# Performance work log

Measured on AMD Instinct MI355X. Metric: run time of the kernel, lower is better.

## Reference

```python
import jax, jax.numpy as jnp
from jax import lax

D_MODEL = 2048
BATCH = 4
SEQ = 2048
DEPTH = 2
DEC_BATCH = 128
DEC_SEQ = 4
PAST_LEN = 16384

HGRN_WIDTH = D_MODEL // 2
HGRN_HEAD_DIM = 128
HGRN_HEADS = HGRN_WIDTH // HGRN_HEAD_DIM
HGRN_CHUNK = 64
POOL_WIDTH = D_MODEL - HGRN_WIDTH
POOL_WINDOWS = (2, 4, 8, 16)
POOL_GROUPS = len(POOL_WINDOWS)
POOL_GROUP_DIM = POOL_WIDTH // POOL_GROUPS
POOL_BUF = max(POOL_WINDOWS) - 1
IN_PROJ_WIDTH = 4 * HGRN_WIDTH + POOL_WIDTH
PEER_HEADS = 8
PEER_N_KEYS = 128
PEER_N_EXPERTS = PEER_N_KEYS ** 2
PEER_TOPK = 16
PEER_QUERY_DIM = 256
PEER_HALF = PEER_QUERY_DIM // 2
PEER_BLOCK = 128
N_MOD = 6
EPS = 1e-6


def rmsnorm(x, g):
    xf = x.astype(jnp.float32)
    y = xf * lax.rsqrt(jnp.mean(xf * xf, axis=-1, keepdims=True) + EPS)
    return (y * g.astype(jnp.float32)).astype(x.dtype)


def modulate(x, shift, scale):
    return x * (1 + scale[:, None]) + shift[:, None]


def hgrn2_chunked(q, k, v, log_f, s0, chunk):
    dt = v.dtype
    B, T, H, DK = q.shape
    DV = v.shape[-1]
    n = -(-T // chunk)
    pad = n * chunk - T

    def prep(a):
        a = jnp.pad(a.astype(jnp.float32), ((0, 0), (0, pad), (0, 0), (0, 0)))
        return a.reshape(B, n, chunk, H, a.shape[-1]).swapaxes(0, 1)

    mask = jnp.tril(jnp.ones((chunk, chunk), dtype=bool))[None, :, :, None, None]

    def step(S, inp):
        qc, kc, vc, gc = inp
        G = jnp.cumsum(gc, axis=1)
        o_inter = jnp.einsum('bthk,bhkv->bthv', qc * jnp.exp(G), S)
        diff = G[:, :, None] - G[:, None, :]
        decay = jnp.exp(jnp.where(mask, diff, -jnp.inf))
        A = jnp.einsum('bthk,bshk,btshk->bths', qc, kc, decay)
        o_intra = jnp.einsum('bths,bshv->bthv', A, vc)
        g_end = G[:, -1]
        k_dec = kc * jnp.exp(g_end[:, None] - G)
        S_new = jnp.exp(g_end)[..., None] * S + jnp.einsum('bshk,bshv->bhkv', k_dec, vc)
        return S_new, o_inter + o_intra

    S_fin, o = lax.scan(step, s0.astype(jnp.float32), (prep(q), prep(k), prep(v), prep(log_f)))
    o = o.swapaxes(0, 1).reshape(B, n * chunk, H, DV)[:, :T]
    return o.astype(dt), S_fin.astype(s0.dtype)


def multiscale_pool(v, buf, start_pos):
    B, T, W = v.shape
    full = jnp.concatenate([buf.astype(v.dtype), v], axis=1)
    cs = jnp.pad(jnp.cumsum(full.astype(jnp.float32), axis=1), ((0, 0), (1, 0), (0, 0)))
    pos = start_pos + jnp.arange(T, dtype=jnp.int32)
    vf = v.astype(jnp.float32)
    outs = []
    for gi, w in enumerate(POOL_WINDOWS):
        sl = slice(gi * POOL_GROUP_DIM, (gi + 1) * POOL_GROUP_DIM)
        hi = cs[:, POOL_BUF + 1:POOL_BUF + 1 + T, sl]
        lo = cs[:, POOL_BUF + 1 - w:POOL_BUF + 1 - w + T, sl]
        cnt = jnp.minimum(w, pos + 1).astype(jnp.float32)
        outs.append((hi - lo) / cnt[None, :, None] - vf[..., sl])
    pooled = jnp.stack(outs, axis=2)
    return pooled, full[:, -POOL_BUF:]


def peer_ffn(h, wq, keys, u_tab, v_tab):
    B, T, D = h.shape
    N = B * T
    xt = h.reshape(N, D)
    qry = (xt @ wq).reshape(N, PEER_HEADS, 2, PEER_HALF).astype(jnp.float32)
    qry = qry * lax.rsqrt(jnp.mean(qry * qry, axis=-1, keepdims=True) + EPS)
    scores = jnp.einsum('nhpd,hpkd->nhpk', qry, keys.astype(jnp.float32))
    s1, i1 = lax.top_k(scores[:, :, 0], PEER_TOPK)
    s2, i2 = lax.top_k(scores[:, :, 1], PEER_TOPK)
    cand = (s1[..., :, None] + s2[..., None, :]).reshape(N, PEER_HEADS, PEER_TOPK * PEER_TOPK)
    cidx = (i1[..., :, None] * PEER_N_KEYS + i2[..., None, :]).reshape(N, PEER_HEADS, PEER_TOPK * PEER_TOPK)
    top_s, top_pos = lax.top_k(cand, PEER_TOPK)
    eidx = jnp.take_along_axis(cidx, top_pos, axis=-1)
    gate = jax.nn.softmax(top_s, axis=-1).astype(h.dtype)
    nb = -(-N // PEER_BLOCK)
    pad = nb * PEER_BLOCK - N
    xb = jnp.pad(xt, ((0, pad), (0, 0))).reshape(nb, PEER_BLOCK, D)
    eb = jnp.pad(eidx, ((0, pad), (0, 0), (0, 0))).reshape(nb, PEER_BLOCK, PEER_HEADS, PEER_TOPK)
    gb = jnp.pad(gate, ((0, pad), (0, 0), (0, 0))).reshape(nb, PEER_BLOCK, PEER_HEADS, PEER_TOPK)

    def block(args):
        xs, es, gs = args
        u = u_tab[es]
        a = jax.nn.gelu(jnp.einsum('bd,bhkd->bhk', xs, u), approximate=False) * gs
        return jnp.einsum('bhk,bhkd->bd', a, v_tab[es])

    out = lax.map(block, (xb, eb, gb)).reshape(nb * PEER_BLOCK, D)[:N]
    return out.reshape(B, T, D)


def hybrid_layer(x, c, hgrn_state, pool_buf, start_pos, lb, w_ada, b_ada, norm1_g, norm2_g,
                 w_in, w_out, hgrn_norm_g, pool_w, pool_b, pool_scale,
                 peer_wq, peer_keys, peer_u, peer_v):
    B, T, D = x.shape
    mod = jax.nn.silu(c) @ w_ada + b_ada
    sh1, sc1, g1, sh2, sc2, g2 = jnp.split(mod, N_MOD, axis=-1)
    h = modulate(rmsnorm(x, norm1_g), sh1, sc1)
    z = h @ w_in
    zq, zf, zi, zg, zp = jnp.split(
        z, [HGRN_WIDTH, 2 * HGRN_WIDTH, 3 * HGRN_WIDTH, 4 * HGRN_WIDTH], axis=-1)

    def heads(a):
        return a.reshape(B, T, HGRN_HEADS, HGRN_HEAD_DIM)

    q = jax.nn.silu(heads(zq))
    zf32 = heads(zf).astype(jnp.float32)
    lbh = lb.reshape(HGRN_HEADS, HGRN_HEAD_DIM).astype(jnp.float32)
    log_f = jnp.logaddexp(jnp.log(lbh), jnp.log1p(-lbh) + jax.nn.log_sigmoid(zf32))
    k = (1 - lbh) * jax.nn.sigmoid(-zf32)
    o, new_state = hgrn2_chunked(q, k, heads(zi), log_f, hgrn_state, min(HGRN_CHUNK, T))
    o_a = (rmsnorm(o, hgrn_norm_g) * jax.nn.silu(heads(zg))).reshape(B, T, HGRN_WIDTH)

    pooled, new_buf = multiscale_pool(zp, pool_buf, start_pos)
    pooled = pooled.astype(x.dtype)
    o_b = (jnp.einsum('btgi,gio->btgo', pooled, pool_w)
           + pool_b.reshape(POOL_GROUPS, POOL_GROUP_DIM)) * pool_scale.reshape(POOL_GROUPS, POOL_GROUP_DIM)
    o_b = o_b.reshape(B, T, POOL_WIDTH)

    mix = jnp.concatenate([o_a, o_b], axis=-1) @ w_out
    x = x + g1[:, None] * mix

    h2 = modulate(rmsnorm(x, norm2_g), sh2, sc2)
    x = x + g2[:, None] * peer_ffn(h2, peer_wq, peer_keys, peer_u, peer_v)
    return x, new_state, new_buf


def setup_inputs(seed: int = 0) -> dict:
    key = jax.random.key(seed)
    ks = jax.random.split(key, 24)

    def nrm(k, shape, scale):
        return jax.random.normal(k, shape, jnp.float32) * scale

    D = D_MODEL
    return {
        "x_prompt": nrm(ks[0], (BATCH, SEQ, D), 1.0),
        "x_sample": nrm(ks[1], (DEC_BATCH, DEC_SEQ, D), 1.0),
        "c_prompt": nrm(ks[2], (BATCH, D), 1.0),
        "c_sample": nrm(ks[3], (DEC_BATCH, D), 1.0),
        "state_hgrn": nrm(ks[4], (DEPTH, DEC_BATCH, HGRN_HEADS, HGRN_HEAD_DIM, HGRN_HEAD_DIM), 0.2),
        "state_pool": nrm(ks[5], (DEPTH, DEC_BATCH, POOL_BUF, POOL_WIDTH), 1.0),
        "w_ada": nrm(ks[6], (DEPTH, D, N_MOD * D), 0.5 * D ** -0.5),
        "b_ada": nrm(ks[7], (DEPTH, N_MOD * D), 0.01),
        "norm1_g": 1.0 + nrm(ks[8], (DEPTH, D), 0.02),
        "norm2_g": 1.0 + nrm(ks[9], (DEPTH, D), 0.02),
        "w_in": nrm(ks[10], (DEPTH, D, IN_PROJ_WIDTH), D ** -0.5),
        "w_out": nrm(ks[11], (DEPTH, D, D), D ** -0.5),
        "lb_logits": nrm(ks[12], (DEPTH, HGRN_WIDTH), 1.0),
        "hgrn_norm_g": 1.0 + nrm(ks[13], (DEPTH, HGRN_HEAD_DIM), 0.02),
        "pool_w": nrm(ks[14], (DEPTH, POOL_GROUPS, POOL_GROUP_DIM, POOL_GROUP_DIM), POOL_GROUP_DIM ** -0.5),
        "pool_b": nrm(ks[15], (DEPTH, POOL_WIDTH), 0.01),
        "pool_scale": 1.0 + nrm(ks[16], (DEPTH, POOL_WIDTH), 0.02),
        "peer_wq": nrm(ks[17], (DEPTH, D, PEER_HEADS * PEER_QUERY_DIM), D ** -0.5),
        "peer_keys": nrm(ks[18], (DEPTH, PEER_HEADS, 2, PEER_N_KEYS, PEER_HALF), PEER_HALF ** -0.5),
        "peer_u": nrm(ks[19], (DEPTH, PEER_N_EXPERTS, D), D ** -0.5),
        "peer_v": nrm(ks[20], (DEPTH, PEER_N_EXPERTS, D), PEER_HEADS ** -0.5),
        "final_g": 1.0 + nrm(ks[21], (D,), 0.02),
        "w_ada_final": nrm(ks[22], (D, 2 * D), 0.5 * D ** -0.5),
        "b_ada_final": nrm(ks[23], (2 * D,), 0.01),
    }


def reference(x_prompt, x_sample, c_prompt, c_sample, state_hgrn, state_pool,
              w_ada, b_ada, norm1_g, norm2_g, w_in, w_out, lb_logits, hgrn_norm_g,
              pool_w, pool_b, pool_scale, peer_wq, peer_keys, peer_u, peer_v,
              final_g, w_ada_final, b_ada_final):
    lb_all = jnp.cumsum(jax.nn.softmax(lb_logits.astype(jnp.float32), axis=0), axis=0)
    lb_all = lb_all - lb_all[0:1]

    zero_state = jnp.zeros((BATCH, HGRN_HEADS, HGRN_HEAD_DIM, HGRN_HEAD_DIM), x_prompt.dtype)
    zero_buf = jnp.zeros((BATCH, POOL_BUF, POOL_WIDTH), x_prompt.dtype)

    xp, xs = x_prompt, x_sample
    sp_list, bp_list, ss_list, bs_list = [], [], [], []
    for l in range(DEPTH):
        w = (lb_all[l], w_ada[l], b_ada[l], norm1_g[l], norm2_g[l], w_in[l], w_out[l],
             hgrn_norm_g[l], pool_w[l], pool_b[l], pool_scale[l],
             peer_wq[l], peer_keys[l], peer_u[l], peer_v[l])
        xp, sp, bp = hybrid_layer(xp, c_prompt, zero_state, zero_buf, 0, *w)
        xs, ss, bs = hybrid_layer(xs, c_sample, state_hgrn[l], state_pool[l], PAST_LEN, *w)
        sp_list.append(sp)
        bp_list.append(bp)
        ss_list.append(ss)
        bs_list.append(bs)

    def final_norm(x, c):
        mod = jax.nn.silu(c) @ w_ada_final + b_ada_final
        sh, sc = jnp.split(mod, 2, axis=-1)
        return modulate(rmsnorm(x, final_g), sh, sc)

    y_prompt = final_norm(xp, c_prompt)
    y_sample = final_norm(xs, c_sample)
    return (y_prompt, y_sample, jnp.stack(sp_list), jnp.stack(bp_list), jnp.stack(ss_list), jnp.stack(bs_list))
```

## Files before the change

### kernel.hip

```cpp
#ifndef HIPEMU
#include <hip/hip_runtime.h>
#include <cstdio>
#endif
#include <stdint.h>

#ifndef CFG_PB
#define CFG_PB 4
#define CFG_SEQ 2048
#define CFG_DB 128
#endif

#ifdef HIPEMU
#define DEV inline
#define LAS
#define READLANE_I(v, l) emu_readlane((v), (l))
#define READLANE_F(v, l) emu_readlane_f((v), (l))
#define MFMA_BF16(a, b, c) emu_mfma_bf16_16x16x32((a), (b), (c))
#define MFMA_F32(a, b, c) emu_mfma_f32_16x16x4((a), (b), (c))
#define __expf expf
#define __logf logf
#else
#define DEV __device__ __forceinline__
#define LAS __attribute__((address_space(3)))
#define READLANE_I(v, l) __builtin_amdgcn_readlane((v), (l))
#define READLANE_F(v, l) __uint_as_float((unsigned)__builtin_amdgcn_readlane((int)__float_as_uint(v), (l)))
#define MFMA_BF16(a, b, c) __builtin_amdgcn_mfma_f32_16x16x32_bf16((a), (b), (c), 0, 0, 0)
#define MFMA_F32(a, b, c) __builtin_amdgcn_mfma_f32_16x16x4f32((a), (b), (c), 0, 0, 0)
#endif

typedef unsigned short bf16_t;
typedef short bf16x8 __attribute__((ext_vector_type(8)));
typedef float f32x4 __attribute__((ext_vector_type(4)));
typedef unsigned u32x4 __attribute__((ext_vector_type(4)));
typedef unsigned u32x2 __attribute__((ext_vector_type(2)));

namespace cfg {
constexpr int D = 2048, PB = CFG_PB, SEQ = CFG_SEQ, DB = CFG_DB, DSEQ = 4;
constexpr int NP = PB * SEQ, NS = DB * DSEQ, NTOK = NP + NS, MPAD = (NTOK + 255) / 256 * 256;
constexpr int NC = PB + DB;
constexpr int HH = 8, HD = 128, PW = 1024, PBUF = 15, ZW = 5120;
constexpr int NE = 16384;
constexpr int NMOD = 6 * D;
constexpr int MODW = 2 * NMOD + 2 * D;
constexpr float EPS = 1e-6f;
constexpr int NCHAIN = PB * HH;
constexpr size_t OFF_Y = 0;
constexpr size_t OFF_HP = (size_t)NTOK * D;
constexpr size_t OFF_PP = OFF_HP + (size_t)2 * PB * HH * HD * HD;
constexpr size_t OFF_HS = OFF_PP + (size_t)2 * PB * PBUF * PW;
constexpr size_t OFF_PS = OFF_HS + (size_t)2 * DB * HH * HD * HD;
constexpr size_t OUT_TOTAL = OFF_PS + (size_t)2 * DB * PBUF * PW;
}
using namespace cfg;

struct Params {
    const float *x_prompt, *x_sample, *c_prompt, *c_sample, *state_hgrn, *state_pool, *w_ada, *b_ada, *norm1_g, *norm2_g, *w_in, *w_out,
        *lb_logits, *hgrn_norm_g, *pool_w, *pool_b, *pool_scale, *peer_wq, *peer_keys, *peer_u, *peer_v, *final_g, *w_ada_final, *b_ada_final;
    float* out;
    unsigned* bar; float* modbuf; bf16_t* csil; bf16_t* wt_ada; bf16_t* wt_in; bf16_t* wt_out; bf16_t* wt_q; bf16_t* wt_pool;
    unsigned char* u8; unsigned char* v8; float* su; float* sv; float* iscu; float* part; bf16_t* hg_oin; bf16_t* hg_ds; float* hg_gam; bf16_t* hg_qh; bf16_t* hg_sc; bf16_t* hA; bf16_t* hB; bf16_t* z; bf16_t* pooled; bf16_t* cat; bf16_t* xa; bf16_t* xb; float* qry; unsigned short* eidx; float* gate; bf16_t* ab16;
    int ph_lo, ph_hi;
};

DEV float bf2f(unsigned v) { return __uint_as_float(v << 16); }
#ifdef HIPEMU
DEV unsigned f2bf(float f) { unsigned u = __float_as_uint(f); u += 0x7fffu + ((u >> 16) & 1u); return u >> 16; }
DEV unsigned pack2(float lo, float hi) { return f2bf(lo) | (f2bf(hi) << 16); }
#else
typedef float f32x2_t __attribute__((ext_vector_type(2)));
typedef __bf16 bf16x2_t __attribute__((ext_vector_type(2)));
DEV unsigned pack2(float lo, float hi) { const f32x2_t v = {lo, hi}; return __builtin_bit_cast(unsigned, __builtin_convertvector(v, bf16x2_t)); }
DEV unsigned f2bf(float f) { return (unsigned)__builtin_bit_cast(unsigned short, (__bf16)f); }
#endif
DEV float lo16(unsigned w) { return __uint_as_float(w << 16); }
DEV float hi16(unsigned w) { return __uint_as_float(w & 0xffff0000u); }
DEV float wave_sum(float v) { v += __shfl_xor(v, 32); v += __shfl_xor(v, 16); v += __shfl_xor(v, 8); v += __shfl_xor(v, 4); v += __shfl_xor(v, 2); v += __shfl_xor(v, 1); return v; }
DEV float wave_max(float v) { v = fmaxf(v, __shfl_xor(v, 32)); v = fmaxf(v, __shfl_xor(v, 16)); v = fmaxf(v, __shfl_xor(v, 8)); v = fmaxf(v, __shfl_xor(v, 4)); v = fmaxf(v, __shfl_xor(v, 2)); v = fmaxf(v, __shfl_xor(v, 1)); return v; }
DEV float sigmoidf_(float x) { return 1.0f / (1.0f + __expf(-x)); }
DEV float siluf_(float x) { return x / (1.0f + __expf(-x)); }
DEV float gelu_erf(float x) { return 0.5f * x * (1.0f + erff(x * 0.70710678118f)); }
#ifdef HIPEMU
DEV int wave_id() { return (int)(threadIdx.x >> 6); }
#else
// ... 407 lines not shown
        _Pragma("unroll") for (int s2 = 0; s2 < 2; ++s2) { const bf16x8 bf = __builtin_bit_cast(bf16x8, bw[s2]); \
            _Pragma("unroll") for (int rt = 0; rt < ADA_RT; ++rt) { const bf16x8 af = *(const bf16x8*)(Ab + (16 * rt + rho) * ADA_AS + 32 * s2 + 8 * gam); acc[rt] = MFMA_BF16(af, bf, acc[rt]); } } } while (0)
    static_assert(NCH % 3 == 2, "chunk ring");
    ADA_WLOAD(wa, 0); ADA_WLOAD(wb, 1); ADA_WLOAD(wc2, 2); ADA_CLOAD(0);
    for (int kc = 0; kc + 2 < NCH; kc += 3) { ADA_CHUNK(wa, kc); ADA_CHUNK(wb, kc + 1); ADA_CHUNK(wc2, kc + 2); }
    ADA_CHUNK(wa, NCH - 2); ADA_CHUNK(wb, NCH - 1);
#undef ADA_WLOAD
#undef ADA_CLOAD
#undef ADA_CHUNK
    const float bv = bias[cw + 16 * w + rho];
#pragma unroll
    for (int rt = 0; rt < ADA_RT; ++rt)
#pragma unroll
        for (int r = 0; r < 4; ++r) { const int row = 16 * rt + 4 * gam + r; if (row < NC) p.modbuf[(size_t)row * MODW + n0 + 16 * w + rho] = acc[rt][r] + bv; }
    __syncthreads();
}
DEV int cvt_job_tiles(int j) { const int K = j < 9 ? 2048 : 256; const int N = j < 2 ? NMOD : (j == 2 ? 2 * D : (j < 5 ? ZW : (j < 9 ? D : 256))); return (K / 64) * (N / 64); }
constexpr int TBL_SLOT = 10240, TBL_VP1 = 4 * NE - 2 * TBL_SLOT;
DEV int gemm_in_idle_blocks() { const int nwg = (MPAD / 256) * (ZW / 256), G = (int)gridDim.x, rounds = (nwg + G - 1) / G, full = nwg - (rounds - 1) * G; return G - full; }
DEV bool tbl_deferred() { return gemm_in_idle_blocks() >= 32; }
DEV void table_row_to_fp8(const Params& p, int vr, int lane) {
    const int l = vr / (2 * NE), which = (vr % (2 * NE)) / NE, e = vr % NE, rr = l * NE + e;
    const float* src = (which ? p.peer_v : p.peer_u) + (size_t)rr * D;
    f32x4 v[8]; float am = 0.f;
#pragma unroll
    for (int k = 0; k < 8; ++k) { v[k] = *(const f32x4*)(src + 4 * lane + 256 * k); am = fmaxf(am, fmaxf(fmaxf(fabsf(v[k][0]), fabsf(v[k][1])), fmaxf(fabsf(v[k][2]), fabsf(v[k][3])))); }
    am = wave_max(am);
    unsigned char* tab = (which ? p.v8 : p.u8) + (size_t)l * NE * (D / 2);
    const float sc = am > 0.f ? 6.0f / am : 1.0f;
#pragma unroll
    for (int k = 0; k < 8; ++k) *(unsigned short*)(tab + ((size_t)k * NE + e) * 128 + 2 * lane) = (unsigned short)fp4x4_enc(v[k][0] * sc, v[k][1] * sc, v[k][2] * sc, v[k][3] * sc);
    if (lane == 0) (which ? p.sv : p.su)[rr] = am > 0.f ? am * (1.0f / 6.0f) : 1.0f;
}
DEV void phase_tbl_slot(const Params& p, int l) {
    const int idle = gemm_in_idle_blocks(), first = (int)gridDim.x - idle;
    if (idle < 32 || (int)blockIdx.x < first) return;
    const int gw = ((int)blockIdx.x - first) * 8 + wave_id(), nw = idle * 8, lo = TBL_VP1 + l * TBL_SLOT;
    for (int vr = lo + gw; vr < lo + TBL_SLOT; vr += nw) table_row_to_fp8(p, vr, threadIdx.x & 63);
}
DEV void phase_convert(const Params& p, unsigned char* lds, int part) {
    float* tile = (float*)lds;
    const int tid = threadIdx.x;
    const int q_lo = part == 0 ? 0 : 3, q_hi = part == 0 ? 3 : 17;
    int total = 0;
#pragma unroll
    for (int q = 0; q < 17; ++q) if (q >= q_lo && q < q_hi) total += cvt_job_tiles(q);
    for (int tl = blockIdx.x; tl < total; tl += gridDim.x) {
        int j = 0, loc = 0, base = 0;
#pragma unroll
        for (int q = 0; q < 17; ++q) if (q >= q_lo && q < q_hi) { const int cnt = cvt_job_tiles(q); if (tl >= base && tl < base + cnt) { j = q; loc = tl - base; } base += cnt; }
        const float* src; bf16_t* dst; int K = 2048, N;
        if (j < 2) { N = NMOD; src = p.w_ada + (size_t)j * 2048 * NMOD; dst = p.wt_ada + (size_t)j * NMOD * 2048; }
        else if (j == 2) { N = 2 * D; src = p.w_ada_final; dst = p.wt_ada + (size_t)2 * NMOD * 2048; }
        else if (j < 5) { N = ZW; src = p.w_in + (size_t)(j - 3) * 2048 * ZW; dst = p.wt_in + (size_t)(j - 3) * ZW * 2048; }
        else if (j < 7) { N = D; src = p.w_out + (size_t)(j - 5) * D * D; dst = p.wt_out + (size_t)(j - 5) * D * D; }
// ... 4 lines not shown
    }
    const size_t gt = (size_t)blockIdx.x * 512 + tid, gs = (size_t)gridDim.x * 512;
    if (part == 1) {
        constexpr int NADA = ADA_UNITS;
        const int vend = tbl_deferred() ? TBL_VP1 : 4 * NE, R1 = vend - 2048;
        const bool uneven = (int)gridDim.x > NADA + 16;
        for (int seg = 0; seg < 2; ++seg) {
            int gw, nw, r_lo, r_hi;
            if (!uneven) { if (seg) break; gw = blockIdx.x * 8 + wave_id(); nw = gridDim.x * 8; r_lo = 0; r_hi = vend; }
            else if (seg == 0) { gw = blockIdx.x * 8 + wave_id(); nw = gridDim.x * 8; r_lo = 0; r_hi = R1; }
            else { if ((int)blockIdx.x < NADA) break; gw = ((int)blockIdx.x - NADA) * 8 + wave_id(); nw = ((int)gridDim.x - NADA) * 8; r_lo = R1; r_hi = vend; }
            for (int vr = r_lo + gw; vr < r_hi; vr += nw) table_row_to_fp8(p, vr, tid & 63);
        }
    }
    if (part == 0) for (size_t i = gt; i < (size_t)256 * D / 8; i += gs) {
        const int row = (int)(i / (D / 8)), c8 = (int)(i % (D / 8)) * 8; u32x4 w = (u32x4){0u, 0u, 0u, 0u};
        if (row < NC) { const float* s = (row < PB ? p.c_prompt + (size_t)row * D : p.c_sample + (size_t)(row - PB) * D) + c8;
            const f32x4 a = *(const f32x4*)s, b = *(const f32x4*)(s + 4);
            w.x = pack2(siluf_(a[0]), siluf_(a[1])); w.y = pack2(siluf_(a[2]), siluf_(a[3])); w.z = pack2(siluf_(b[0]), siluf_(b[1])); w.w = pack2(siluf_(b[2]), siluf_(b[3])); }
        *(u32x4*)(p.csil + i * 8) = w;
    }
}

DEV void phase_norm(const Params& p, const float* xlo, const float* xhi, const bf16_t* x16, const float* gn, int sh_off, int sc_off, bf16_t* obf, float* of32) {
    const int lane = threadIdx.x & 63, gw = blockIdx.x * 8 + wave_id(), nw = gridDim.x * 8;
    for (int t = gw; t < NTOK; t += nw) {
        const float* xr = x16 ? nullptr : (t < NP ? xlo + (size_t)t * D : xhi + (size_t)(t - NP) * D);
        const float* mrow = p.modbuf + (size_t)tok_batch(t) * MODW;
        f32x4 v[8]; float ss = 0.f;
#pragma unroll
        for (int c = 0; c < 4; ++c) { const int col = c * 512 + lane * 8;
            if (x16) { const u32x4 xw = *(const u32x4*)(x16 + (size_t)t * D + col); v[2 * c] = (f32x4){lo16(xw.x), hi16(xw.x), lo16(xw.y), hi16(xw.y)}; v[2 * c + 1] = (f32x4){lo16(xw.z), hi16(xw.z), lo16(xw.w), hi16(xw.w)}; }
            else { v[2 * c] = *(const f32x4*)(xr + col); v[2 * c + 1] = *(const f32x4*)(xr + col + 4); }
#pragma unroll
            for (int j = 0; j < 4; ++j) ss += v[2 * c][j] * v[2 * c][j] + v[2 * c + 1][j] * v[2 * c + 1][j]; }
        ss = wave_sum(ss);
        const float rstd = rsqrtf(ss * (1.0f / D) + EPS);
#pragma unroll
        for (int c = 0; c < 4; ++c) { const int col = c * 512 + lane * 8; f32x4 y[2];
#pragma unroll
            for (int q = 0; q < 2; ++q) { const f32x4 g4 = *(const f32x4*)(gn + col + 4 * q), sc = *(const f32x4*)(mrow + sc_off + col + 4 * q), sh = *(const f32x4*)(mrow + sh_off + col + 4 * q);
                y[q] = (v[2 * c + q] * rstd) * g4 * (sc + 1.0f) + sh; }
            if (obf) { u32x4 w; w.x = pack2(y[0][0], y[0][1]); w.y = pack2(y[0][2], y[0][3]); w.z = pack2(y[1][0], y[1][1]); w.w = pack2(y[1][2], y[1][3]); *(u32x4*)(obf + (size_t)t * D + col) = w; }
            else { *(f32x4*)(of32 + (size_t)t * D + col) = y[0]; *(f32x4*)(of32 + (size_t)t * D + col + 4) = y[1]; }
        }
    }
}

namespace hg {
constexpr int QS = 136, VS = 72;
constexpr int O_QT = 0, O_QH = O_QT + 64 * QS * 2, O_KT = O_QH + 64 * QS * 2, O_KDT = O_KT + 160 * QS * 2, O_VT = O_KDT + 128 * VS * 2,
              O_AB = O_VT + 128 * VS * 2, O_GS = O_AB + 64 * VS * 2, O_END = O_GS + 4 * 128 * 4;
constexpr int OS = 132;
static_assert(O_END <= 163840 - 64, "HGRN LDS layout too large");
constexpr int NCHUNK = SEQ / 64, NUNIT = PB * HH * NCHUNK;
}
DEV int kt_rowbase(int i) { return i == 0 ? 0 : (i == 1 ? 16 : (i == 2 ? 48 : 96)); }

DEV void hgrn_pre_unit(const Params& p, int l, int unit, unsigned char* lds) {
    using namespace hg;
    const int tid = threadIdx.x, lane = tid & 63, w = tid >> 6, g = lane >> 4, c16 = lane & 15;
    const int c = unit % NCHUNK, bh = unit / NCHUNK, b = bh / HH, h = bh % HH;
    bf16_t* Qt = (bf16_t*)(lds + O_QT); bf16_t* Qh = (bf16_t*)(lds + O_QH); bf16_t* Kt = (bf16_t*)(lds + O_KT);
    bf16_t* Kdt = (bf16_t*)(lds + O_KDT); bf16_t* Vt = (bf16_t*)(lds + O_VT); bf16_t* Ab = (bf16_t*)(lds + O_AB); float* Gs = (float*)(lds + O_GS);
    const int kk = tid & 127, sj = tid >> 7;
    float lbv = 0.f;
    if (l > 0) lbv = sigmoidf_(p.lb_logits[HH * HD + h * HD + kk] - p.lb_logits[h * HD + kk]);
// ... 453 lines not shown
                u32x4 hi, lo; unsigned hw[4], lw[4];
#pragma unroll
                for (int j = 0; j < 4; ++j) { hw[j] = pack2(v[2 * j], v[2 * j + 1]); lw[j] = pack2(v[2 * j] - lo16(hw[j]), v[2 * j + 1] - hi16(hw[j])); }
                hi = (u32x4){hw[0], hw[1], hw[2], hw[3]}; lo = (u32x4){lw[0], lw[1], lw[2], lw[3]};
                kh[ph][ks] = __builtin_bit_cast(bf16x8, hi); kl[ph][ks] = __builtin_bit_cast(bf16x8, lo); }
        const int first = fixed ? (int)(blockIdx.x >> 3) : (int)blockIdx.x, stride = fixed ? nq : (int)gridDim.x;
        for (int tt0 = first; tt0 < ntt; tt0 += SEL_NT * stride) {
            int ntile = 0;
#pragma unroll
            for (int k = 0; k < SEL_NT; ++k) if (tt0 + k * stride < ntt) ntile = k + 1;
            select_step(p, l, tt0, stride, ntile, h, lds, kh, kl);
        }
    }
}

constexpr int PEER_TB = 272;
struct PeerDeal { int xs_first, xs_step, t_begin, t_end; };
DEV PeerDeal peer_deal() {
    PeerDeal d; const bool sl = (gridDim.x % 8u) == 0u;
    const int nranks = sl ? (int)(gridDim.x >> 3) : (int)gridDim.x, rank = sl ? (int)(blockIdx.x >> 3) : (int)blockIdx.x, tpr = (NTOK + nranks - 1) / nranks;
    d.xs_first = sl ? (int)(blockIdx.x & 7) : 0; d.xs_step = sl ? 8 : 1; d.t_begin = rank * tpr; d.t_end = d.t_begin + tpr < NTOK ? d.t_begin + tpr : NTOK;
    return d;
}
struct PeerTok { u32x4 e0, e1, h[4]; };
DEV void peer_fetch_u(const Params& p, int t, int c0, int g8, PeerTok& k) {
    const u32x4* ep = (const u32x4*)(p.eidx + (size_t)t * 128 + 16 * g8); k.e0 = ep[0]; k.e1 = ep[1];
    const u32x4* hp = (const u32x4*)(p.hB + (size_t)t * D + c0);
#pragma unroll
    for (int i = 0; i < 4; ++i) k.h[i] = hp[i];
}
DEV void phase_peer_u(const Params& p, int l, unsigned char* lds) {
    const int lane = threadIdx.x & 63, w = wave_id(), j8 = lane & 7, g8 = lane >> 3;
    const bool b2 = (j8 & 4) != 0, b1 = (j8 & 2) != 0, b0 = (j8 & 1) != 0;
    const PeerDeal dl = peer_deal();
    const unsigned char* U = p.u8 + (size_t)l * NE * (D / 2);
    for (int xs = dl.xs_first; xs < 8; xs += dl.xs_step) {
        const int c0 = 256 * xs + 32 * j8;
        const unsigned char* Us = U + (size_t)xs * NE * 128; const unsigned joff = 16u * (unsigned)j8;
        PeerTok nx; if (dl.t_begin + w < dl.t_end) peer_fetch_u(p, dl.t_begin + w, c0, g8, nx);
        for (int t = dl.t_begin + w; t < dl.t_end; t += 8) {
            const PeerTok cu = nx;
            const unsigned ew[8] = {cu.e0.x, cu.e0.y, cu.e0.z, cu.e0.w, cu.e1.x, cu.e1.y, cu.e1.z, cu.e1.w}; unsigned ev[16];
#pragma unroll
            for (int i = 0; i < 8; ++i) { ev[2 * i] = ew[i] & 0xffffu; ev[2 * i + 1] = ew[i] >> 16; }
            u32x4 q[16];
#pragma unroll
            for (int i = 0; i < 16; ++i) q[i] = *(const u32x4*)(Us + (ev[i] * 128u + joff));
            if (t + 8 < dl.t_end) peer_fetch_u(p, t + 8, c0, g8, nx);
            const unsigned hw[16] = {cu.h[0].x, cu.h[0].y, cu.h[0].z, cu.h[0].w, cu.h[1].x, cu.h[1].y, cu.h[1].z, cu.h[1].w, cu.h[2].x, cu.h[2].y, cu.h[2].z, cu.h[2].w, cu.h[3].x, cu.h[3].y, cu.h[3].z, cu.h[3].w};
            float ps[16];
#pragma unroll
            for (int i = 0; i < 16; ++i) { unsigned dq[16]; fp4x8_decb(q[i].x, dq); fp4x8_decb(q[i].y, dq + 4); fp4x8_decb(q[i].z, dq + 8); fp4x8_decb(q[i].w, dq + 12);
                float a = 0.f, b = 0.f;
#pragma unroll
                for (int k = 0; k < 8; ++k) { a = dot2bf(dq[2 * k], hw[2 * k], a); b = dot2bf(dq[2 * k + 1], hw[2 * k + 1], b); }
                ps[i] = a + b; }
            float q8[8], q4[4], q2[2];
#pragma unroll
            for (int k = 0; k < 8; ++k) { const float keep = b2 ? ps[8 + k] : ps[k], send = b2 ? ps[k] : ps[8 + k]; q8[k] = keep + DPP_HMIRROR(send); }
#pragma unroll
            for (int k = 0; k < 4; ++k) { const float keep = b1 ? q8[4 + k] : q8[k], send = b1 ? q8[k] : q8[4 + k]; q4[k] = keep + DPP_XOR2(send); }
#pragma unroll
            for (int k = 0; k < 2; ++k) { const float keep = b0 ? q4[2 + k] : q4[k], send = b0 ? q4[k] : q4[2 + k]; q2[k] = keep + DPP_XOR1(send); }
            float* dst = p.part + ((size_t)t * 8 + xs) * 128 + 16 * g8 + 2 * j8; *(f32x2*)dst = (f32x2){q2[0], q2[1]};
        }
    }
}
DEV void phase_peer_c(const Params& p, int l) {
    const size_t n = (size_t)NTOK * 128, gs = (size_t)gridDim.x * 512;
    for (size_t i = (size_t)blockIdx.x * 512 + threadIdx.x; i < n; i += gs) {
        const size_t t = i >> 7; const int pr = (int)(i & 127); float sacc = 0.f;
        const int e = p.eidx[i]; const float su = p.su[l * NE + e], sv = p.sv[l * NE + e], gt = p.gate[i];
#pragma unroll
        for (int x = 0; x < 8; ++x) sacc += p.part[(t * 8 + x) * 128 + pr];
        p.ab16[i] = (bf16_t)f2bf(gelu_erf(sacc * su) * gt * sv);
    }
}
struct PeerTokV { u32x4 e0, e1, a0, a1; u32x2 x1; f32x4 g2; };
DEV void peer_fetch_v(const Params& p, int l, int t, int col, int g8, PeerTokV& k) {
    const u32x4* ep = (const u32x4*)(p.eidx + (size_t)t * 128 + 16 * g8); k.e0 = ep[0]; k.e1 = ep[1];
    const u32x4* ap = (const u32x4*)(p.ab16 + (size_t)t * 128 + 16 * g8); k.a0 = ap[0]; k.a1 = ap[1];
    k.x1 = *(const u32x2*)(p.xa + (size_t)t * D + col); k.g2 = *(const f32x4*)(p.modbuf + (size_t)tok_batch(t) * MODW + l * NMOD + 5 * D + col);
}
DEV void phase_peer_v(const Params& p, int l, unsigned char* lds) {
    const int lane = threadIdx.x & 63, w = wave_id(), j8 = lane & 7, g8 = lane >> 3;
    const bool b3 = (g8 & 1) != 0, b4 = (g8 & 2) != 0, b5 = (g8 & 4) != 0;
    const PeerDeal dl = peer_deal();
    const unsigned char* V = p.v8 + (size_t)l * NE * (D / 2);
    for (int xs = dl.xs_first; xs < 8; xs += dl.xs_step) {
        const int col = 256 * xs + 32 * j8 + (b3 ? 16 : 0) + (b4 ? 8 : 0) + (b5 ? 4 : 0);
        const unsigned char* Vs = V + (size_t)xs * NE * 128; const unsigned joff = 16u * (unsigned)j8;
        PeerTokV nx; if (dl.t_begin + w < dl.t_end) peer_fetch_v(p, l, dl.t_begin + w, col, g8, nx);
        for (int t = dl.t_begin + w; t < dl.t_end; t += 8) {
            const PeerTokV cu = nx;
            const unsigned ew[8] = {cu.e0.x, cu.e0.y, cu.e0.z, cu.e0.w, cu.e1.x, cu.e1.y, cu.e1.z, cu.e1.w}; unsigned ev[16];
#pragma unroll
            for (int i = 0; i < 8; ++i) { ev[2 * i] = ew[i] & 0xffffu; ev[2 * i + 1] = ew[i] >> 16; }
            u32x4 q[16];
// ... 114 lines not shown
typedef const __attribute__((address_space(4))) unsigned char* kargp_t;
__device__ __forceinline__ kargp_t karg_ptr() { kargp_t kp = (kargp_t)__builtin_amdgcn_kernarg_segment_ptr(); asm volatile("" : "+s"(kp)); return kp; }
#define LOADP() Params p; __builtin_memcpy(&p, karg_ptr(), sizeof(Params))
#define IN(k) (PH_BIT(k) && ph_lo <= (k) && (k) < ph_hi)
#define GLDS ((LAS unsigned char*)lds_raw)
__global__ void __launch_bounds__(512, 2) mega_fwd(Params p_unused)
#endif
{
#ifndef HIPEMU
    extern __shared__ __attribute__((aligned(16))) unsigned char lds_raw[];
    unsigned char* lds = lds_raw;
    if (threadIdx.x == 0) { *(volatile unsigned*)(lds_raw + LDS_BARW) = 0u; *(volatile unsigned*)(lds_raw + LDS_BARW + 4) = 0u; }
    __syncthreads();
    int ph_lo, ph_hi; XcdBarrier bar;
    { LOADP(); ph_lo = p.ph_lo; ph_hi = p.ph_hi; bar.bar = p.bar; bar.x = 0; bar.st = nullptr; }
    const bool multi = (ph_hi - ph_lo) > 1;
    if (multi) bar = xcd_barrier_post(bar.bar, (volatile LAS unsigned*)(lds_raw + LDS_BARW));
#define GRID_BAR() do { if (multi) xcd_barrier(bar); } while (0)
#endif
    if (IN(0)) { for (int rep = 0; rep < DUP_N(0); ++rep) { LOADP(); for (int u = blockIdx.x; u < ADA_UNITS; u += gridDim.x) ada_direct_unit(p, u, lds); } }
    if (IN(1)) { LOADP(); phase_convert(p, lds, 1); GRID_BAR(); }
#define LAYER(l) do { \
        constexpr int base = 2 + 12 * (l); \
        if (IN(base + 0)) { for (int rep = 0; rep < DUP_N(base + 0); ++rep) { LOADP(); phase_norm(p, p.x_prompt, p.x_sample, (l) == 0 ? (const bf16_t*)nullptr : p.xb, p.norm1_g + (l) * D, (l) * NMOD + 0 * D, (l) * NMOD + 1 * D, p.hA, nullptr); GRID_BAR(); } } \
        if (IN(base + 1)) { for (int rep = 0; rep < DUP_N(base + 1); ++rep) { LOADP(); \
            pg8::Gemm g{p.hA, p.wt_in + (size_t)(l) * ZW * D, MPAD, ZW, D}; pg8::StaticOrder S; S.init(MPAD, ZW, gridDim.x, blockIdx.x); \
            pg8::EpiBf16 E{p.z, ZW}; \
            pg8::gemm_phase<pg8::EpiBf16, pg8::StaticOrder>(GLDS, g, S, E); } } \
        if (IN(base + 1)) { LOADP(); phase_tbl_slot(p, (l)); GRID_BAR(); } \
        if (IN(base + 2)) { for (int rep = 0; rep < DUP_N(base + 2); ++rep) { LOADP(); phase_mix1(p, (l), lds); GRID_BAR(); } } \
        if (IN(base + 3)) { for (int rep = 0; rep < DUP_N(base + 3); ++rep) { LOADP(); phase_mix2(p, (l)); GRID_BAR(); } } \
        if (IN(base + 4)) { LOADP(); phase_mix3(p, (l), lds); } \
        if (IN(base + 4)) { LOADP(); \
            pg8::Gemm g{p.pooled, p.wt_pool + (size_t)(l) * 1024 * 256, 4 * MPAD, 1024, 256}; pg8::PoolOrder S{(int)gridDim.x, (int)(gridDim.x - 1 - blockIdx.x)}; \
            pg8::EpiPool E{p.cat, p.pool_b + (l) * PW, p.pool_scale + (l) * PW}; \
            pg8::gemm_phase<pg8::EpiPool, pg8::PoolOrder>(GLDS, g, S, E); \
            GRID_BAR(); } \
        if (IN(base + 5)) { for (int rep = 0; rep < DUP_N(base + 5); ++rep) { LOADP(); \
            pg8::Gemm g{p.cat, p.wt_out + (size_t)(l) * D * D, MBIG, D, D}; pg8::StaticOrder S; S.init(MBIG, D, gridDim.x, blockIdx.x); \
            pg8::EpiResid E{p.x_prompt, p.x_sample, (l) == 0 ? (const bf16_t*)nullptr : p.xb, p.modbuf + (l) * NMOD + 2 * D, p.xa}; \
            pg8::gemm_phase<pg8::EpiResid, pg8::StaticOrder>(GLDS, g, S, E); \
            { SmallResid sf{E.xlo, E.xhi, E.x16, E.gmod, E.out}; small_gemm(p.cat, p.wt_out + (size_t)(l) * D * D, D, lds, sf); } \
            GRID_BAR(); } } \
        if (IN(base + 6)) { for (int rep = 0; rep < DUP_N(base + 6); ++rep) { LOADP(); phase_norm(p, nullptr, nullptr, p.xa, p.norm2_g + (l) * D, (l) * NMOD + 3 * D, (l) * NMOD + 4 * D, p.hB, nullptr); GRID_BAR(); } } \
        if (IN(base + 7)) { for (int rep = 0; rep < DUP_N(base + 7); ++rep) { LOADP(); \
            pg8::Gemm g{p.hB, p.wt_q + (size_t)(l) * D * D, MBIG, D, D}; pg8::StaticOrder S; S.init(MBIG, D, gridDim.x, blockIdx.x); \
            pg8::EpiF32 E{p.qry, D}; \
            pg8::gemm_phase<pg8::EpiF32, pg8::StaticOrder>(GLDS, g, S, E); \
            { SmallF32 sf{p.qry}; small_gemm(p.hB, p.wt_q + (size_t)(l) * D * D, D, lds, sf); } \
            GRID_BAR(); } } \
        if (IN(base + 8)) { for (int rep = 0; rep < DUP_N(base + 8); ++rep) { LOADP(); phase_select(p, (l), lds); GRID_BAR(); } } \
        if (IN(base + 9)) { for (int rep = 0; rep < DUP_N(base + 9); ++rep) { LOADP(); phase_peer_u(p, (l), lds); GRID_BAR(); } } \
        if (IN(base + 10)) { LOADP(); phase_peer_c(p, (l)); GRID_BAR(); } \
        if (IN(base + 11)) { for (int rep = 0; rep < DUP_N(base + 11); ++rep) { LOADP(); phase_peer_v(p, (l), lds); GRID_BAR(); } } \
    } while (0)
    LAYER(0);
    LAYER(1);
    if (IN(26)) { LOADP(); phase_norm(p, nullptr, nullptr, p.xb, p.final_g, 2 * NMOD, 2 * NMOD + D, nullptr, p.out + OFF_Y); }
#undef LAYER
#undef IN
#undef GRID_BAR
#undef GLDS
#undef LOADP
}

struct WsLayout { size_t bar, modbuf, csil, wt_ada, wt_in, wt_out, wt_q, wt_pool, u8, v8, su, sv, iscu, part, hg_oin, hg_ds, hg_gam, hg_qh, hg_sc, hA, hB, z, pooled, cat, xa, xb, qry, eidx, gate, ab16, end; };
static WsLayout ws_layout() {
    WsLayout L; size_t o = 0;
    auto take = [&](size_t bytes) { const size_t r = o; o += (bytes + 255) & ~(size_t)255; return r; };
    L.bar = take(16384);
    L.modbuf = take((size_t)256 * MODW * 4);
    L.csil = take((size_t)256 * D * 2);
    L.wt_ada = take((size_t)MODW * D * 2);
    L.wt_in = take((size_t)2 * ZW * D * 2);
    L.wt_out = take((size_t)2 * D * D * 2);
    L.wt_q = take((size_t)2 * D * D * 2);
    L.wt_pool = take((size_t)2 * 1024 * 256 * 2);
    L.u8 = take((size_t)2 * NE * D);
    L.v8 = take((size_t)2 * NE * D);
    L.su = take((size_t)2 * NE * 4);
    L.sv = take((size_t)2 * NE * 4);
    L.iscu = take((size_t)MPAD * 128 * 4);
    L.part = take((size_t)MPAD * 8 * 128 * 4);
    L.hg_oin = take((size_t)hg::NUNIT * 64 * 128 * 2);
    L.hg_ds = take((size_t)hg::NUNIT * 128 * 128 * 2);
    L.hg_gam = take((size_t)hg::NUNIT * 128 * 4);
    L.hg_qh = take((size_t)NP * 1024 * 2);
    L.hg_sc = take((size_t)hg::NUNIT * 128 * 128 * 2);
    L.hA = take((size_t)MPAD * D * 2);
    L.hB = take((size_t)MPAD * D * 2);
    L.z = take((size_t)MPAD * ZW * 2);
    L.pooled = take((size_t)4 * MPAD * 256 * 2);
    L.cat = take((size_t)MPAD * D * 2);
    L.xa = take((size_t)MPAD * D * 2);
    L.xb = take((size_t)MPAD * D * 2);
    L.qry = take((size_t)MPAD * D * 4);
    L.eidx = take((size_t)MPAD * 128 * 2);
    L.gate = take((size_t)MPAD * 128 * 4);
    L.ab16 = take((size_t)MPAD * 128 * 2);
    L.end = o;
    return L;
}
static void fill_params(Params& p, void* const* d_in, void* d_out, void* d_ws) {
    const float** f = (const float**)&p;
    for (int i = 0; i < 24; ++i) f[i] = (const float*)d_in[i];
    p.out = (float*)d_out;
    const WsLayout L = ws_layout(); unsigned char* w = (unsigned char*)d_ws;
    p.bar = (unsigned*)(w + L.bar); p.modbuf = (float*)(w + L.modbuf); p.csil = (bf16_t*)(w + L.csil); p.wt_ada = (bf16_t*)(w + L.wt_ada); p.wt_in = (bf16_t*)(w + L.wt_in);
    p.wt_out = (bf16_t*)(w + L.wt_out); p.wt_q = (bf16_t*)(w + L.wt_q); p.wt_pool = (bf16_t*)(w + L.wt_pool); p.u8 = w + L.u8; p.v8 = w + L.v8; p.su = (float*)(w + L.su); p.sv = (float*)(w + L.sv); p.iscu = (float*)(w + L.iscu); p.part = (float*)(w + L.part); p.hg_oin = (bf16_t*)(w + L.hg_oin); p.hg_ds = (bf16_t*)(w + L.hg_ds); p.hg_gam = (float*)(w + L.hg_gam); p.hg_qh = (bf16_t*)(w + L.hg_qh); p.hg_sc = (bf16_t*)(w + L.hg_sc);
    p.hA = (bf16_t*)(w + L.hA); p.hB = (bf16_t*)(w + L.hB); p.z = (bf16_t*)(w + L.z); p.pooled = (bf16_t*)(w + L.pooled); p.cat = (bf16_t*)(w + L.cat);
    p.xa = (bf16_t*)(w + L.xa); p.xb = (bf16_t*)(w + L.xb); p.qry = (float*)(w + L.qry); p.eidx = (unsigned short*)(w + L.eidx); p.gate = (float*)(w + L.gate); p.ab16 = (bf16_t*)(w + L.ab16);
}

#ifndef HIPEMU
#ifndef MK_ONE_LAUNCH
#define MK_ONE_LAUNCH 1
#endif
extern "C" void kernel_launch(void* const* d_in, const int* in_sizes, int n_in, void* d_out, int out_size, void* d_ws, size_t ws_size, hipStream_t stream) {
    static int grid = 0;
    if (grid == 0) {
        const WsLayout L = ws_layout();
        if (n_in != 24 || (size_t)out_size != OUT_TOTAL || ws_size < L.end) { fprintf(stderr, "kernel_launch: unexpected shapes (n_in %d, out %d, ws %zu < %zu)\n", n_in, out_size, ws_size, L.end); grid = -1; return; }
        int dev = 0, cus = 0, per_cu = 0;
        hipGetDevice(&dev); hipDeviceGetAttribute(&cus, hipDeviceAttributeMultiprocessorCount, dev);
        if (hipFuncSetAttribute((const void*)mega_fwd, hipFuncAttributeMaxDynamicSharedMemorySize, LDS_BYTES) != hipSuccess) { fprintf(stderr, "kernel_launch: hipFuncSetAttribute failed\n"); grid = -1; return; }
        hipOccupancyMaxActiveBlocksPerMultiprocessor(&per_cu, (const void*)mega_fwd, 512, LDS_BYTES);
        (void)hipGetLastError();
        if (per_cu < 1) fprintf(stderr, "kernel_launch: occupancy query says %d blocks per CU\n", per_cu);
        grid = cus;
    }
    if (grid < 0) return;
    Params p{};
// ... 11 lines not shown
```

Measured before the change: 2.108 ms.

## Use int4 sdot8 for PEER down-projection with split-int8 activations

The PEER U table changes from fp4 with a per-row scale to symmetric int4 with a scale per 256-column block. The second norm also writes the PEER input activations as int8 values split into two signed int4 nibble planes, with a per-32-element scale. The PEER U dot products then run on the integer sdot8 instruction instead of decoding fp4 to bf16 and doing dot2 steps, and the per-block U scales are applied when the partial sums are reduced. This is meant to remove decode and ALU cost in the gather-heavy expert scoring loop. In exchange it adds quantisation work and extra workspace writes in the norm phase, and it changes numerical accuracy.

```diff
diff --git a/kernel.hip b/kernel.hip
--- a/kernel.hip
+++ b/kernel.hip
@@ -17,6 +17,7 @@
 #define READLANE_F(v, l) emu_readlane_f((v), (l))
 #define MFMA_BF16(a, b, c) emu_mfma_bf16_16x16x32((a), (b), (c))
 #define MFMA_F32(a, b, c) emu_mfma_f32_16x16x4((a), (b), (c))
+#define SDOT8(a, b, c) emu_sdot8((a), (b), (c))
 #define __expf expf
 #define __logf logf
 #else
@@ -26,6 +27,7 @@
 #define READLANE_F(v, l) __uint_as_float((unsigned)__builtin_amdgcn_readlane((int)__float_as_uint(v), (l)))
 #define MFMA_BF16(a, b, c) __builtin_amdgcn_mfma_f32_16x16x32_bf16((a), (b), (c), 0, 0, 0)
 #define MFMA_F32(a, b, c) __builtin_amdgcn_mfma_f32_16x16x4f32((a), (b), (c), 0, 0, 0)
+#define SDOT8(a, b, c) __builtin_amdgcn_sdot8((int)(a), (int)(b), (c), false)
 #endif
 
 typedef unsigned short bf16_t;
@@ -58,7 +60,7 @@
         *lb_logits, *hgrn_norm_g, *pool_w, *pool_b, *pool_scale, *peer_wq, *peer_keys, *peer_u, *peer_v, *final_g, *w_ada_final, *b_ada_final;
     float* out;
     unsigned* bar; float* modbuf; bf16_t* csil; bf16_t* wt_ada; bf16_t* wt_in; bf16_t* wt_out; bf16_t* wt_q; bf16_t* wt_pool;
-    unsigned char* u8; unsigned char* v8; float* su; float* sv; float* iscu; float* part; bf16_t* hg_oin; bf16_t* hg_ds; float* hg_gam; bf16_t* hg_qh; bf16_t* hg_sc; bf16_t* hA; bf16_t* hB; bf16_t* z; bf16_t* pooled; bf16_t* cat; bf16_t* xa; bf16_t* xb; float* qry; unsigned short* eidx; float* gate; bf16_t* ab16;
+    unsigned char* u8; unsigned char* v8; float* su; float* sv; unsigned* hd; float* hs; float* part; bf16_t* hg_oin; bf16_t* hg_ds; float* hg_gam; bf16_t* hg_qh; bf16_t* hg_sc; bf16_t* hA; bf16_t* hB; bf16_t* z; bf16_t* pooled; bf16_t* cat; bf16_t* xa; bf16_t* xb; float* qry; unsigned short* eidx; float* gate; bf16_t* ab16;
     int ph_lo, ph_hi;
 };
 
@@ -512,15 +514,31 @@
 DEV void table_row_to_fp8(const Params& p, int vr, int lane) {
     const int l = vr / (2 * NE), which = (vr % (2 * NE)) / NE, e = vr % NE, rr = l * NE + e;
     const float* src = (which ? p.peer_v : p.peer_u) + (size_t)rr * D;
-    f32x4 v[8]; float am = 0.f;
-#pragma unroll
-    for (int k = 0; k < 8; ++k) { v[k] = *(const f32x4*)(src + 4 * lane + 256 * k); am = fmaxf(am, fmaxf(fmaxf(fabsf(v[k][0]), fabsf(v[k][1])), fmaxf(fabsf(v[k][2]), fabsf(v[k][3])))); }
-    am = wave_max(am);
+    f32x4 v[8];
+#pragma unroll
+    for (int k = 0; k < 8; ++k) v[k] = *(const f32x4*)(src + 4 * lane + 256 * k);
     unsigned char* tab = (which ? p.v8 : p.u8) + (size_t)l * NE * (D / 2);
-    const float sc = am > 0.f ? 6.0f / am : 1.0f;
-#pragma unroll
-    for (int k = 0; k < 8; ++k) *(unsigned short*)(tab + ((size_t)k * NE + e) * 128 + 2 * lane) = (unsigned short)fp4x4_enc(v[k][0] * sc, v[k][1] * sc, v[k][2] * sc, v[k][3] * sc);
-    if (lane == 0) (which ? p.sv : p.su)[rr] = am > 0.f ? am * (1.0f / 6.0f) : 1.0f;
+    if (which) {
+        float am = 0.f;
+#pragma unroll
+        for (int k = 0; k < 8; ++k) am = fmaxf(am, fmaxf(fmaxf(fabsf(v[k][0]), fabsf(v[k][1])), fmaxf(fabsf(v[k][2]), fabsf(v[k][3]))));
+        am = wave_max(am);
+        const float sc = am > 0.f ? 6.0f / am : 1.0f;
+#pragma unroll
+        for (int k = 0; k < 8; ++k) *(unsigned short*)(tab + ((size_t)k * NE + e) * 128 + 2 * lane) = (unsigned short)fp4x4_enc(v[k][0] * sc, v[k][1] * sc, v[k][2] * sc, v[k][3] * sc);
+        if (lane == 0) p.sv[rr] = am > 0.f ? am * (1.0f / 6.0f) : 1.0f;
+    } else {
+#pragma unroll
+        for (int k = 0; k < 8; ++k) {
+            const float am = wave_max(fmaxf(fmaxf(fabsf(v[k][0]), fabsf(v[k][1])), fmaxf(fabsf(v[k][2]), fabsf(v[k][3]))));
+            const float sc = am > 0.f ? 7.0f / am : 1.0f;
+            unsigned nb = 0u;
+#pragma unroll
+            for (int j = 0; j < 4; ++j) { int q = (int)rintf(v[k][j] * sc); q = q > 7 ? 7 : (q < -7 ? -7 : q); nb |= ((unsigned)q & 15u) << (4 * j); }
+            *(unsigned short*)(tab + ((size_t)k * NE + e) * 128 + 2 * lane) = (unsigned short)nb;
+            if (lane == 0) p.su[(size_t)rr * 8 + k] = am > 0.f ? am * (1.0f / 7.0f) : 1.0f;
+        }
+    }
 }
 DEV void phase_tbl_slot(const Params& p, int l) {
     const int idle = gemm_in_idle_blocks(), first = (int)gridDim.x - idle;
@@ -571,7 +589,7 @@
     }
 }
 
-DEV void phase_norm(const Params& p, const float* xlo, const float* xhi, const bf16_t* x16, const float* gn, int sh_off, int sc_off, bf16_t* obf, float* of32) {
+DEV void phase_norm(const Params& p, const float* xlo, const float* xhi, const bf16_t* x16, const float* gn, int sh_off, int sc_off, bf16_t* obf, float* of32, unsigned* hd, float* hs) {
     const int lane = threadIdx.x & 63, gw = blockIdx.x * 8 + wave_id(), nw = gridDim.x * 8;
     for (int t = gw; t < NTOK; t += nw) {
         const float* xr = x16 ? nullptr : (t < NP ? xlo + (size_t)t * D : xhi + (size_t)(t - NP) * D);
@@ -592,6 +610,15 @@
                 y[q] = (v[2 * c + q] * rstd) * g4 * (sc + 1.0f) + sh; }
             if (obf) { u32x4 w; w.x = pack2(y[0][0], y[0][1]); w.y = pack2(y[0][2], y[0][3]); w.z = pack2(y[1][0], y[1][1]); w.w = pack2(y[1][2], y[1][3]); *(u32x4*)(obf + (size_t)t * D + col) = w; }
             else { *(f32x4*)(of32 + (size_t)t * D + col) = y[0]; *(f32x4*)(of32 + (size_t)t * D + col + 4) = y[1]; }
+            if (hd) {
+                float am = fmaxf(fmaxf(fmaxf(fabsf(y[0][0]), fabsf(y[0][1])), fmaxf(fabsf(y[0][2]), fabsf(y[0][3]))), fmaxf(fmaxf(fabsf(y[1][0]), fabsf(y[1][1])), fmaxf(fabsf(y[1][2]), fabsf(y[1][3]))));
+                am = fmaxf(am, DPP_XOR1(am)); am = fmaxf(am, DPP_XOR2(am));
+                const float sc = am > 0.f ? 119.0f / am : 1.0f; unsigned w1 = 0u, w0 = 0u;
+#pragma unroll
+                for (int jj = 0; jj < 8; ++jj) { const int hq = (int)rintf(y[jj >> 2][jj & 3] * sc), d1 = (hq + 8) >> 4, d0 = hq - 16 * d1; w1 |= ((unsigned)d1 & 15u) << (4 * jj); w0 |= ((unsigned)d0 & 15u) << (4 * jj); }
+                const size_t blk = (size_t)t * 64 + c * 16 + (lane >> 2);
+                hd[blk * 8 + (lane & 3)] = w1; hd[blk * 8 + 4 + (lane & 3)] = w0;
+                if ((lane & 3) == 0) hs[blk] = am > 0.f ? am * (1.0f / 119.0f) : 1.0f; }
         }
     }
 }
@@ -1091,12 +1118,10 @@
     d.xs_first = sl ? (int)(blockIdx.x & 7) : 0; d.xs_step = sl ? 8 : 1; d.t_begin = rank * tpr; d.t_end = d.t_begin + tpr < NTOK ? d.t_begin + tpr : NTOK;
     return d;
 }
-struct PeerTok { u32x4 e0, e1, h[4]; };
-DEV void peer_fetch_u(const Params& p, int t, int c0, int g8, PeerTok& k) {
+struct PeerTok { u32x4 e0, e1, d1, d0; float hs; };
+DEV void peer_fetch_u(const Params& p, int t, int blk, int g8, PeerTok& k) {
     const u32x4* ep = (const u32x4*)(p.eidx + (size_t)t * 128 + 16 * g8); k.e0 = ep[0]; k.e1 = ep[1];
-    const u32x4* hp = (const u32x4*)(p.hB + (size_t)t * D + c0);
-#pragma unroll
-    for (int i = 0; i < 4; ++i) k.h[i] = hp[i];
+    const u32x4* hp = (const u32x4*)(p.hd + ((size_t)t * 64 + blk) * 8); k.d1 = hp[0]; k.d0 = hp[1]; k.hs = p.hs[(size_t)t * 64 + blk];
 }
 DEV void phase_peer_u(const Params& p, int l, unsigned char* lds) {
     const int lane = threadIdx.x & 63, w = wave_id(), j8 = lane & 7, g8 = lane >> 3;
@@ -1104,9 +1129,9 @@
     const PeerDeal dl = peer_deal();
     const unsigned char* U = p.u8 + (size_t)l * NE * (D / 2);
     for (int xs = dl.xs_first; xs < 8; xs += dl.xs_step) {
-        const int c0 = 256 * xs + 32 * j8;
+        const int blk = 8 * xs + j8;
         const unsigned char* Us = U + (size_t)xs * NE * 128; const unsigned joff = 16u * (unsigned)j8;
-        PeerTok nx; if (dl.t_begin + w < dl.t_end) peer_fetch_u(p, dl.t_begin + w, c0, g8, nx);
+        PeerTok nx; if (dl.t_begin + w < dl.t_end) peer_fetch_u(p, dl.t_begin + w, blk, g8, nx);
         for (int t = dl.t_begin + w; t < dl.t_end; t += 8) {
             const PeerTok cu = nx;
             const unsigned ew[8] = {cu.e0.x, cu.e0.y, cu.e0.z, cu.e0.w, cu.e1.x, cu.e1.y, cu.e1.z, cu.e1.w}; unsigned ev[16];
@@ -1115,15 +1140,15 @@
             u32x4 q[16];
 #pragma unroll
             for (int i = 0; i < 16; ++i) q[i] = *(const u32x4*)(Us + (ev[i] * 128u + joff));
-            if (t + 8 < dl.t_end) peer_fetch_u(p, t + 8, c0, g8, nx);
-            const unsigned hw[16] = {cu.h[0].x, cu.h[0].y, cu.h[0].z, cu.h[0].w, cu.h[1].x, cu.h[1].y, cu.h[1].z, cu.h[1].w, cu.h[2].x, cu.h[2].y, cu.h[2].z, cu.h[2].w, cu.h[3].x, cu.h[3].y, cu.h[3].z, cu.h[3].w};
+            if (t + 8 < dl.t_end) peer_fetch_u(p, t + 8, blk, g8, nx);
             float ps[16];
 #pragma unroll
-            for (int i = 0; i < 16; ++i) { unsigned dq[16]; fp4x8_decb(q[i].x, dq); fp4x8_decb(q[i].y, dq + 4); fp4x8_decb(q[i].z, dq + 8); fp4x8_decb(q[i].w, dq + 12);
-                float a = 0.f, b = 0.f;
-#pragma unroll
-                for (int k = 0; k < 8; ++k) { a = dot2bf(dq[2 * k], hw[2 * k], a); b = dot2bf(dq[2 * k + 1], hw[2 * k + 1], b); }
-                ps[i] = a + b; }
+            for (int i = 0; i < 16; ++i) {
+                int a1 = SDOT8(q[i].x, cu.d1.x, 0), a0 = SDOT8(q[i].x, cu.d0.x, 0);
+                a1 = SDOT8(q[i].y, cu.d1.y, a1); a0 = SDOT8(q[i].y, cu.d0.y, a0);
+                a1 = SDOT8(q[i].z, cu.d1.z, a1); a0 = SDOT8(q[i].z, cu.d0.z, a0);
+                a1 = SDOT8(q[i].w, cu.d1.w, a1); a0 = SDOT8(q[i].w, cu.d0.w, a0);
+                ps[i] = (float)(a1 * 16 + a0) * cu.hs; }
             float q8[8], q4[4], q2[2];
 #pragma unroll
             for (int k = 0; k < 8; ++k) { const float keep = b2 ? ps[8 + k] : ps[k], send = b2 ? ps[k] : ps[8 + k]; q8[k] = keep + DPP_HMIRROR(send); }
@@ -1139,10 +1164,12 @@
     const size_t n = (size_t)NTOK * 128, gs = (size_t)gridDim.x * 512;
     for (size_t i = (size_t)blockIdx.x * 512 + threadIdx.x; i < n; i += gs) {
         const size_t t = i >> 7; const int pr = (int)(i & 127); float sacc = 0.f;
-        const int e = p.eidx[i]; const float su = p.su[l * NE + e], sv = p.sv[l * NE + e], gt = p.gate[i];
-#pragma unroll
-        for (int x = 0; x < 8; ++x) sacc += p.part[(t * 8 + x) * 128 + pr];
-        p.ab16[i] = (bf16_t)f2bf(gelu_erf(sacc * su) * gt * sv);
+        const int e = p.eidx[i]; const float sv = p.sv[l * NE + e], gt = p.gate[i];
+        const float* sup = p.su + ((size_t)l * NE + e) * 8; const f32x4 s0 = *(const f32x4*)sup, s1 = *(const f32x4*)(sup + 4);
+        const float sx[8] = {s0[0], s0[1], s0[2], s0[3], s1[0], s1[1], s1[2], s1[3]};
+#pragma unroll
+        for (int x = 0; x < 8; ++x) sacc += p.part[(t * 8 + x) * 128 + pr] * sx[x];
+        p.ab16[i] = (bf16_t)f2bf(gelu_erf(sacc) * gt * sv);
     }
 }
 struct PeerTokV { u32x4 e0, e1, a0, a1; u32x2 x1; f32x4 g2; };
@@ -1303,7 +1330,7 @@
     if (IN(1)) { LOADP(); phase_convert(p, lds, 1); GRID_BAR(); }
 #define LAYER(l) do { \
         constexpr int base = 2 + 12 * (l); \
-        if (IN(base + 0)) { for (int rep = 0; rep < DUP_N(base + 0); ++rep) { LOADP(); phase_norm(p, p.x_prompt, p.x_sample, (l) == 0 ? (const bf16_t*)nullptr : p.xb, p.norm1_g + (l) * D, (l) * NMOD + 0 * D, (l) * NMOD + 1 * D, p.hA, nullptr); GRID_BAR(); } } \
+        if (IN(base + 0)) { for (int rep = 0; rep < DUP_N(base + 0); ++rep) { LOADP(); phase_norm(p, p.x_prompt, p.x_sample, (l) == 0 ? (const bf16_t*)nullptr : p.xb, p.norm1_g + (l) * D, (l) * NMOD + 0 * D, (l) * NMOD + 1 * D, p.hA, nullptr, nullptr, nullptr); GRID_BAR(); } } \
         if (IN(base + 1)) { for (int rep = 0; rep < DUP_N(base + 1); ++rep) { LOADP(); \
             pg8::Gemm g{p.hA, p.wt_in + (size_t)(l) * ZW * D, MPAD, ZW, D}; pg8::StaticOrder S; S.init(MPAD, ZW, gridDim.x, blockIdx.x); \
             pg8::EpiBf16 E{p.z, ZW}; \
@@ -1323,7 +1350,7 @@
             pg8::gemm_phase<pg8::EpiResid, pg8::StaticOrder>(GLDS, g, S, E); \
             { SmallResid sf{E.xlo, E.xhi, E.x16, E.gmod, E.out}; small_gemm(p.cat, p.wt_out + (size_t)(l) * D * D, D, lds, sf); } \
             GRID_BAR(); } } \
-        if (IN(base + 6)) { for (int rep = 0; rep < DUP_N(base + 6); ++rep) { LOADP(); phase_norm(p, nullptr, nullptr, p.xa, p.norm2_g + (l) * D, (l) * NMOD + 3 * D, (l) * NMOD + 4 * D, p.hB, nullptr); GRID_BAR(); } } \
+        if (IN(base + 6)) { for (int rep = 0; rep < DUP_N(base + 6); ++rep) { LOADP(); phase_norm(p, nullptr, nullptr, p.xa, p.norm2_g + (l) * D, (l) * NMOD + 3 * D, (l) * NMOD + 4 * D, p.hB, nullptr, p.hd, p.hs); GRID_BAR(); } } \
         if (IN(base + 7)) { for (int rep = 0; rep < DUP_N(base + 7); ++rep) { LOADP(); \
             pg8::Gemm g{p.hB, p.wt_q + (size_t)(l) * D * D, MBIG, D, D}; pg8::StaticOrder S; S.init(MBIG, D, gridDim.x, blockIdx.x); \
             pg8::EpiF32 E{p.qry, D}; \
@@ -1337,7 +1364,7 @@
     } while (0)
     LAYER(0);
     LAYER(1);
-    if (IN(26)) { LOADP(); phase_norm(p, nullptr, nullptr, p.xb, p.final_g, 2 * NMOD, 2 * NMOD + D, nullptr, p.out + OFF_Y); }
+    if (IN(26)) { LOADP(); phase_norm(p, nullptr, nullptr, p.xb, p.final_g, 2 * NMOD, 2 * NMOD + D, nullptr, p.out + OFF_Y, nullptr, nullptr); }
 #undef LAYER
 #undef IN
 #undef GRID_BAR
@@ -1345,7 +1372,7 @@
 #undef LOADP
 }
 
-struct WsLayout { size_t bar, modbuf, csil, wt_ada, wt_in, wt_out, wt_q, wt_pool, u8, v8, su, sv, iscu, part, hg_oin, hg_ds, hg_gam, hg_qh, hg_sc, hA, hB, z, pooled, cat, xa, xb, qry, eidx, gate, ab16, end; };
+struct WsLayout { size_t bar, modbuf, csil, wt_ada, wt_in, wt_out, wt_q, wt_pool, u8, v8, su, sv, hd, hs, part, hg_oin, hg_ds, hg_gam, hg_qh, hg_sc, hA, hB, z, pooled, cat, xa, xb, qry, eidx, gate, ab16, end; };
 static WsLayout ws_layout() {
     WsLayout L; size_t o = 0;
     auto take = [&](size_t bytes) { const size_t r = o; o += (bytes + 255) & ~(size_t)255; return r; };
@@ -1359,9 +1386,10 @@
     L.wt_pool = take((size_t)2 * 1024 * 256 * 2);
     L.u8 = take((size_t)2 * NE * D);
     L.v8 = take((size_t)2 * NE * D);
-    L.su = take((size_t)2 * NE * 4);
+    L.su = take((size_t)2 * NE * 8 * 4);
     L.sv = take((size_t)2 * NE * 4);
-    L.iscu = take((size_t)MPAD * 128 * 4);
+    L.hd = take((size_t)MPAD * 64 * 32);
+    L.hs = take((size_t)MPAD * 64 * 4);
     L.part = take((size_t)MPAD * 8 * 128 * 4);
     L.hg_oin = take((size_t)hg::NUNIT * 64 * 128 * 2);
     L.hg_ds = take((size_t)hg::NUNIT * 128 * 128 * 2);
@@ -1388,7 +1416,7 @@
     p.out = (float*)d_out;
     const WsLayout L = ws_layout(); unsigned char* w = (unsigned char*)d_ws;
     p.bar = (unsigned*)(w + L.bar); p.modbuf = (float*)(w + L.modbuf); p.csil = (bf16_t*)(w + L.csil); p.wt_ada = (bf16_t*)(w + L.wt_ada); p.wt_in = (bf16_t*)(w + L.wt_in);
-    p.wt_out = (bf16_t*)(w + L.wt_out); p.wt_q = (bf16_t*)(w + L.wt_q); p.wt_pool = (bf16_t*)(w + L.wt_pool); p.u8 = w + L.u8; p.v8 = w + L.v8; p.su = (float*)(w + L.su); p.sv = (float*)(w + L.sv); p.iscu = (float*)(w + L.iscu); p.part = (float*)(w + L.part); p.hg_oin = (bf16_t*)(w + L.hg_oin); p.hg_ds = (bf16_t*)(w + L.hg_ds); p.hg_gam = (float*)(w + L.hg_gam); p.hg_qh = (bf16_t*)(w + L.hg_qh); p.hg_sc = (bf16_t*)(w + L.hg_sc);
+    p.wt_out = (bf16_t*)(w + L.wt_out); p.wt_q = (bf16_t*)(w + L.wt_q); p.wt_pool = (bf16_t*)(w + L.wt_pool); p.u8 = w + L.u8; p.v8 = w + L.v8; p.su = (float*)(w + L.su); p.sv = (float*)(w + L.sv); p.hd = (unsigned*)(w + L.hd); p.hs = (float*)(w + L.hs); p.part = (float*)(w + L.part); p.hg_oin = (bf16_t*)(w + L.hg_oin); p.hg_ds = (bf16_t*)(w + L.hg_ds); p.hg_gam = (float*)(w + L.hg_gam); p.hg_qh = (bf16_t*)(w + L.hg_qh); p.hg_sc = (bf16_t*)(w + L.hg_sc);
     p.hA = (bf16_t*)(w + L.hA); p.hB = (bf16_t*)(w + L.hB); p.z = (bf16_t*)(w + L.z); p.pooled = (bf16_t*)(w + L.pooled); p.cat = (bf16_t*)(w + L.cat);
     p.xa = (bf16_t*)(w + L.xa); p.xb = (bf16_t*)(w + L.xb); p.qry = (float*)(w + L.qry); p.eidx = (unsigned short*)(w + L.eidx); p.gate = (float*)(w + L.gate); p.ab16 = (bf16_t*)(w + L.ab16);
 }
```

Measured after the change: 2.083 ms. About the same (-1.2%).
